# Optimization experiments

Hardware: AMD Instinct MI355X
Metric: run time of the kernel (lower is better)

## Reference

```python
import functools
import math
import jax
import jax.numpy as jnp
from jax import lax

D_MODEL = 1024
BATCH = 2
SEQ = 8192
DEPTH = 2

GRID_W = 64
CTX_LEN = 256
ROPE_THETA = 10000.0
NORM_EPS = 1e-6
NEG_INF = -1e30
BLOCK = 128
WINDOW = 128

A_HEADS = 8
A_KV_HEADS = 2
A_HEAD_DIM = 64
B_HEADS = 4
B_QK_DIM = 64
B_V_DIM = 2 * B_QK_DIM
A_Q_W = A_HEADS * A_HEAD_DIM
A_KV_W = A_KV_HEADS * A_HEAD_DIM
B_QK_W = B_HEADS * 2 * B_QK_DIM
B_V_W = B_HEADS * B_V_DIM
AB_Q_W = A_Q_W + B_QK_W
AB_IN_W = AB_Q_W + 2 * A_KV_W + B_QK_W + B_V_W
AB_OUT_W = A_Q_W + B_V_W

C_HEADS = 16
C_Q_LORA = 384
C_KV_LORA = 256
C_NOPE = 64
C_ROPE = 32
C_V = 64
C_IN_W = C_Q_LORA + C_KV_LORA + C_ROPE
C_OUT_W = C_HEADS * C_V

FFN_HIDDEN = ((8 * D_MODEL + 3 * 256 - 1) // (3 * 256)) * 256

N_EVEN = (DEPTH + 1) // 2
N_ODD = DEPTH // 2

F32 = jnp.float32


def rmsnorm(x, g):
    xf = x.astype(F32)
    y = xf * lax.rsqrt(jnp.mean(xf * xf, axis=-1, keepdims=True) + NORM_EPS)
    return (y * g.astype(F32)).astype(x.dtype)


def modulate(xn, shift, scale):
    return xn * (1.0 + scale) + shift


def joint_softmax(*logits):
    m = functools.reduce(jnp.maximum, [s.max(axis=-1, keepdims=True) for s in logits])
    e = [jnp.exp(s - m) for s in logits]
    inv = 1.0 / functools.reduce(jnp.add, [t.sum(axis=-1, keepdims=True) for t in e])
    return [t * inv for t in e]


def axial_rope_tables(rows, rot_dim):
    row = jnp.repeat(jnp.arange(rows, dtype=F32), GRID_W)
    col = jnp.tile(jnp.arange(GRID_W, dtype=F32), rows)
    axis_dim = rot_dim // 2
    inv_freq = ROPE_THETA ** (-jnp.arange(0, axis_dim, 2, dtype=F32) / axis_dim)
    ang = jnp.concatenate([row[:, None] * inv_freq, col[:, None] * inv_freq], axis=-1)
    return jnp.cos(ang), jnp.sin(ang)


def apply_axial_rope(x, tab):
    cos, sin = tab
    quarter = x.shape[-1] // 4
    xr, xc = jnp.split(x.astype(F32), 2, axis=-1)

    def rot(u, cs, sn):
        u1, u2 = jnp.split(u, 2, axis=-1)
        return jnp.concatenate([u1 * cs - u2 * sn, u2 * cs + u1 * sn], axis=-1)

    out = jnp.concatenate([
        rot(xr, cos[:, None, :quarter], sin[:, None, :quarter]),
        rot(xc, cos[:, None, quarter:], sin[:, None, quarter:])], axis=-1)
    return out.astype(x.dtype)


def to_blocks(t):
    b, n = t.shape[:2]
    return jnp.moveaxis(t.reshape(b, n // BLOCK, BLOCK, *t.shape[2:]), 1, 0)


def from_blocks(t):
    t = jnp.moveaxis(t, 0, 1)
    return t.reshape(t.shape[0], -1, *t.shape[3:])


def swiglu(h, w13, w2):
    gate, up = jnp.split(h @ w13, 2, axis=-1)
    return (jax.nn.silu(gate) * up) @ w2


def lambda_init(layer_idx):
    return 0.8 - 0.6 * math.exp(-0.3 * layer_idx)


def window_gqa_latent(q, k, v, k_ctx, v_ctx, sink):
    bsz, n, _, dh = q.shape
    nb = n // BLOCK
    g = A_HEADS // A_KV_HEADS
    scale = dh ** -0.5
    qb = q.reshape(bsz, nb, BLOCK, A_KV_HEADS, g, dh)

    def band(t):
        tp = jnp.pad(t, ((0, 0), (BLOCK, BLOCK), (0, 0), (0, 0)))
        tp = tp.reshape(bsz, nb + 2, BLOCK, A_KV_HEADS, dh)
        return jnp.concatenate([tp[:, :-2], tp[:, 1:-1], tp[:, 2:]], axis=2)

    kb, vb = band(k), band(v)
    s_loc = jnp.einsum('bnqhgd,bnkhd->bhgnqk', qb, kb).astype(F32) * scale
    s_ctx = jnp.einsum('bnqhgd,bchd->bhgnqc', qb, k_ctx).astype(F32) * scale
    qi = jnp.arange(BLOCK)[:, None]
    kj = jnp.arange(3 * BLOCK)[None, :]
    key_pos = (jnp.arange(nb)[:, None, None] - 1) * BLOCK + kj[None]
    valid = (jnp.abs(kj - BLOCK - qi) <= WINDOW)[None] & (key_pos >= 0) & (key_pos < n)
    s_loc = jnp.where(valid, s_loc, NEG_INF)
    s_sink = sink.astype(F32).reshape(1, A_KV_HEADS, g, 1, 1, 1)
    p_loc, p_ctx, _ = joint_softmax(s_loc, s_ctx, s_sink)
    o = (jnp.einsum('bhgnqk,bnkhd->bnqhgd', p_loc.astype(v.dtype), vb)
         + jnp.einsum('bhgnqc,bchd->bnqhgd', p_ctx.astype(v.dtype), v_ctx))
    return o.reshape(bsz, n, A_HEADS * dh)


def gqa_ctx(q, k, v, sink):
    bsz, t, _, dh = q.shape
    g = A_HEADS // A_KV_HEADS
    qg = q.reshape(bsz, t, A_KV_HEADS, g, dh)
    s = jnp.einsum('bqhgd,bkhd->bhgqk', qg, k).astype(F32) * dh ** -0.5
    p, _ = joint_softmax(s, sink.astype(F32).reshape(1, A_KV_HEADS, g, 1, 1))
    o = jnp.einsum('bhgqk,bkhd->bqhgd', p.astype(v.dtype), v)
    return o.reshape(bsz, t, A_HEADS * dh)


def diff_attend(q, kv_parts, lam):
    scale = q.shape[-1] ** -0.5
    logits = [jnp.einsum('bqhmd,bkhmd->bmhqk', q, k).astype(F32) * scale for k, _ in kv_parts]
    probs = joint_softmax(*logits)
    outs = [jnp.einsum('bhqk,bkhd->bqhd', (p[:, 0] - lam * p[:, 1]).astype(v.dtype), v)
            for p, (_, v) in zip(probs, kv_parts)]
    return functools.reduce(jnp.add, outs)


def diff_out(o, subln_g, lam_init):
    b, t = o.shape[:2]
    return (rmsnorm(o, subln_g) * (1.0 - lam_init)).reshape(b, t, -1)


def ab_queries(p_q):
    b, t = p_q.shape[:2]
    qa = p_q[..., :A_Q_W].reshape(b, t, A_HEADS, A_HEAD_DIM)
    qb = p_q[..., A_Q_W:].reshape(b, t, B_HEADS, 2, B_QK_DIM)
    return qa, qb


def ab_keys_values(p_kv):
    b, t = p_kv.shape[:2]
    o1 = A_KV_W
    o2 = 2 * A_KV_W
    o3 = o2 + B_QK_W
    ka = p_kv[..., :o1].reshape(b, t, A_KV_HEADS, A_HEAD_DIM)
    va = p_kv[..., o1:o2].reshape(b, t, A_KV_HEADS, A_HEAD_DIM)
    kb = p_kv[..., o2:o3].reshape(b, t, B_HEADS, 2, B_QK_DIM)
    vb = p_kv[..., o3:].reshape(b, t, B_HEADS, B_V_DIM)
    return ka, va, kb, vb


def rope_diff(t, tab):
    b, n = t.shape[:2]
    return apply_axial_rope(t.reshape(b, n, B_HEADS * 2, B_QK_DIM), tab).reshape(t.shape)


def mixer_ab(hx, hc, w_in, w_out, sink, lam_vec, subln_g, lam_init, tab, ctx_queries):
    p = hx @ w_in
    qa, qb = ab_queries(p[..., :AB_Q_W])
    ka, va, kb, vb = ab_keys_values(p[..., AB_Q_W:])
    qa, ka = apply_axial_rope(qa, tab), apply_axial_rope(ka, tab)
    qb, kb = rope_diff(qb, tab), rope_diff(kb, tab)
    if ctx_queries:
        pc = hc @ w_in
        cqa, cqb = ab_queries(pc[..., :AB_Q_W])
        cka, cva, ckb, cvb = ab_keys_values(pc[..., AB_Q_W:])
    else:
        cka, cva, ckb, cvb = ab_keys_values(hc @ w_in[:, AB_Q_W:])
    lv = lam_vec.astype(F32)
    lam = jnp.exp(jnp.sum(lv[0] * lv[1])) - jnp.exp(jnp.sum(lv[2] * lv[3])) + lam_init

    oa = window_gqa_latent(qa, ka, va, cka, cva, sink)
    ob = from_blocks(lax.map(lambda qblk: diff_attend(qblk, [(kb, vb), (ckb, cvb)], lam),
                             to_blocks(qb)))
    yx = jnp.concatenate([oa, diff_out(ob, subln_g, lam_init)], axis=-1) @ w_out
    if not ctx_queries:
        return yx, None
    oca = gqa_ctx(cqa, cka, cva, sink)
    ocb = diff_out(diff_attend(cqb, [(ckb, cvb)], lam), subln_g, lam_init)
    yc = jnp.concatenate([oca, ocb], axis=-1) @ w_out
    return yx, yc


def mla_queries(p_q, q_norm_g, wq_b):
    b, t = p_q.shape[:2]
    q = (rmsnorm(p_q, q_norm_g) @ wq_b).reshape(b, t, C_HEADS, C_NOPE + C_ROPE)
    return q[..., :C_NOPE], q[..., C_NOPE:]


def mla_keys_values(p_kv, kv_norm_g, wkv_b):
    b, t = p_kv.shape[:2]
    kv_lat, k_rope = p_kv[..., :C_KV_LORA], p_kv[..., C_KV_LORA:]
    kv = (rmsnorm(kv_lat, kv_norm_g) @ wkv_b).reshape(b, t, C_HEADS, C_NOPE + C_V)
    return kv[..., :C_NOPE], k_rope, kv[..., C_NOPE:]


def mla_attend(q_nope, q_rope, kv_parts):
    scale = (C_NOPE + C_ROPE) ** -0.5
    logits = [(jnp.einsum('bqhd,bkhd->bhqk', q_nope, kn)
               + jnp.einsum('bqhr,bkr->bhqk', q_rope, kr)).astype(F32) * scale
              for kn, kr, _ in kv_parts]
    probs = joint_softmax(*logits)
    outs = [jnp.einsum('bhqk,bkhd->bqhd', p.astype(v.dtype), v) for p, (_, _, v) in zip(probs, kv_parts)]
    return functools.reduce(jnp.add, outs)


def mixer_mla(hx, hc, w_in, q_norm_g, kv_norm_g, wq_b, wkv_b, w_out, tab, ctx_queries):
    bsz, n, _ = hx.shape
    p = hx @ w_in
    qn, qr = mla_queries(p[..., :C_Q_LORA], q_norm_g, wq_b)
    kn, kr, v = mla_keys_values(p[..., C_Q_LORA:], kv_norm_g, wkv_b)
    qr = apply_axial_rope(qr, tab)
    kr = apply_axial_rope(kr[:, :, None, :], tab)[:, :, 0, :]
    if ctx_queries:
        pc = hc @ w_in
        cqn, cqr = mla_queries(pc[..., :C_Q_LORA], q_norm_g, wq_b)
        ckn, ckr, cv = mla_keys_values(pc[..., C_Q_LORA:], kv_norm_g, wkv_b)
    else:
        ckn, ckr, cv = mla_keys_values(hc @ w_in[:, C_Q_LORA:], kv_norm_g, wkv_b)
    o = from_blocks(lax.map(lambda qs: mla_attend(qs[0], qs[1], [(kn, kr, v), (ckn, ckr, cv)]),
                            (to_blocks(qn), to_blocks(qr))))
    yx = o.reshape(bsz, n, C_OUT_W) @ w_out
    if not ctx_queries:
        return yx, None
    oc = mla_attend(cqn, cqr, [(ckn, ckr, cv)])
    yc = oc.reshape(bsz, hc.shape[1], C_OUT_W) @ w_out
    return yx, yc


def setup_inputs(seed: int = 0) -> dict:
    key = jax.random.key(seed)
    ks = jax.random.split(key, 20)

    def nrm(k, shape, scale):
        return jax.random.normal(k, shape, F32) * scale

    d = D_MODEL
    return {
        'x': nrm(ks[0], (BATCH, SEQ, d), 1.0),
        'c': nrm(ks[1], (BATCH, d), 1.0),
        'ctx': nrm(ks[2], (BATCH, CTX_LEN, d), 1.0),
        'c_ctx': nrm(ks[3], (d,), 1.0),
        'ada_w': nrm(ks[4], (DEPTH, d, 6 * d), 0.5 * d ** -0.5),
        'ada_b': nrm(ks[5], (DEPTH, 6 * d), 0.01),
        'norm_g': 1.0 + nrm(ks[6], (DEPTH, 4, d), 0.05),
        'ffn_w13': nrm(ks[7], (DEPTH, d, 2 * FFN_HIDDEN), d ** -0.5),
        'ffn_w2': nrm(ks[8], (DEPTH, FFN_HIDDEN, d), FFN_HIDDEN ** -0.5),
        'ab_w_in': nrm(ks[9], (N_EVEN, d, AB_IN_W), d ** -0.5),
        'ab_w_out': nrm(ks[10], (N_EVEN, AB_OUT_W, d), AB_OUT_W ** -0.5),
        'ab_sink': nrm(ks[11], (N_EVEN, A_HEADS), 0.5),
        'diff_lambda': nrm(ks[12], (N_EVEN, 4, B_QK_DIM), 0.1),
        'diff_subln_g': 1.0 + nrm(ks[13], (N_EVEN, B_V_DIM), 0.05),
        'mla_w_in': nrm(ks[14], (N_ODD, d, C_IN_W), d ** -0.5),
        'mla_q_norm_g': 1.0 + nrm(ks[15], (N_ODD, C_Q_LORA), 0.05),
# ... rest of the reference not shown
```

## Files before the change

### kernel.hip

```cpp
#include <hip/hip_runtime.h>
#include <hip/hip_cooperative_groups.h>
#include <cstdio>
#include <cstdint>
namespace cg = cooperative_groups;
#ifndef MK_PER_PHASE
#define MK_PER_PHASE 0
#endif
namespace pg8 {
#define PG8_LAS __attribute__((address_space(3)))
typedef unsigned short bf16_t;
typedef short bf16x8 __attribute__((ext_vector_type(8)));
typedef float f32x4 __attribute__((ext_vector_type(4)));
typedef unsigned u32x4 __attribute__((ext_vector_type(4)));
constexpr int BM = 256, BK = 64, HALF = 128, HTB = HALF * BK * 2  , STAGE_BYTES = 8 * HTB, NXCD = 8, WGM = 8;

__host__ __device__ __forceinline__ int lds_byte(int r, int c) { const int st = (r >> 4) * 2 + (c >> 5), rr = r & 15, cc = c & 31, ob = rr * 64 + cc * 2; return st * 1024 + (ob ^ (((ob >> 9) & 1) << 5)); }
__host__ __device__ __forceinline__ void stage_rc(int b, int& R, int& C) { const int st = b / 1024, sb = b % 1024, swz = sb ^ (((sb >> 9) & 1) << 5); R = (st >> 1) * 16 + swz / 64; C = (st & 1) * 32 + (swz % 64) / 2; }
__host__ __device__ __forceinline__ int perm32(int rho) { const int n = rho >> 4, i = rho & 15; return 8 * (i >> 2) + 4 * n + (i & 3); }

struct Unit { int pm, pn; };
struct Gemm { const bf16_t* A; const bf16_t* Bt; int M, N, K, lda; };

struct StaticOrder {
    int nM, nN, nwg, G, c;
// ... 358 lines not shown
};

template <class Epi>
DI void run_gemm(LAS unsigned char* lds, const bf16_t* A, int lda, const bf16_t* Bt, int M, int N, int K, const Epi& E) {
    int bx_ = blockIdx.x; asm volatile("" : "+s"(bx_));
    asm volatile("" : "+s"(M), "+s"(N), "+s"(K), "+s"(lda));
    pg8::Gemm g{A, Bt, M, N, K, lda}; pg8::StaticOrder S; S.init(M, N, (int)gridDim.x, bx_);
    pg8::gemm_phase<Epi, pg8::StaticOrder, true, true>(lds, g, S, E);
}

namespace att {
using bf16x8 = __attribute__((ext_vector_type(8))) short;
using s16x4 = __attribute__((ext_vector_type(4))) short;
using f32x16 = __attribute__((ext_vector_type(16))) float;
#define SBAR() __builtin_amdgcn_sched_barrier(0)
#ifndef ATT_MSUM_ALL
#define ATT_MSUM_ALL 1
#endif
#define LBAR() asm volatile("s_waitcnt lgkmcnt(0)\n\ts_barrier" ::: "memory")
constexpr float THR = 11.5f, NEGBIG = -1e30f;
DI int crow(int r, int hi) { return (r & 3) + 8 * (r >> 2) + 4 * hi; }
DI unsigned cvtpk(float lo, float hi) { unsigned r; asm volatile("v_cvt_pk_bf16_f32 %0, %1, %2" : "=v"(r) : "v"(lo), "v"(hi)); return r; }
DI int kswz64(int row, int colB) { return row * 128 + (colB ^ (((row >> 1) & 7) << 4)); }
DI int kswz32(int row, int chunk) { return row * 64 + ((chunk ^ ((row >> 2) & 3)) << 4); }

DI void partialSM(f32x16& p0, f32x16& p1, float& m_reg, float& alpha) {
    if (__builtin_expect(!__all(m_reg == 0.f), 0)) {
#pragma unroll
        for (int r = 0; r < 16; ++r) { p0[r] -= m_reg; p1[r] -= m_reg; }
    }
    float pmax = p0[0];
#pragma unroll
    for (int r = 1; r < 16; ++r) pmax = fmaxf(pmax, p0[r]);
#pragma unroll
    for (int r = 0; r < 16; ++r) pmax = fmaxf(pmax, p1[r]);
    { auto rr = __builtin_amdgcn_permlane32_swap(__float_as_uint(pmax), __float_as_uint(pmax), false, false);
      pmax = fmaxf(__uint_as_float(rr[0]), __uint_as_float(rr[1])); }
    alpha = 1.f;
    if (__builtin_expect(!__all(pmax <= THR), 0)) {
        const float dl = fmaxf(pmax, 0.f); m_reg += dl; alpha = __builtin_amdgcn_exp2f(-dl);
#pragma unroll
        for (int r = 0; r < 16; ++r) { p0[r] -= dl; p1[r] -= dl; }
    }
#pragma unroll
    for (int r = 0; r < 16; ++r) p0[r] = __builtin_amdgcn_exp2f(p0[r]);
}
template <bool VSUM>
DI void finishSM(f32x16& p0, f32x16& p1, float alpha, float& l_reg, bf16x8& pa0, bf16x8& pa1, bf16x8& pa2, bf16x8& pa3) {
#pragma unroll
    for (int r = 0; r < 16; ++r) p1[r] = __builtin_amdgcn_exp2f(p1[r]);
    if constexpr (VSUM) {
        float ps = 0;
#pragma unroll
        for (int r = 0; r < 16; ++r) ps += p0[r];
#pragma unroll
        for (int r = 0; r < 16; ++r) ps += p1[r];
        { auto rr = __builtin_amdgcn_permlane32_swap(__float_as_uint(ps), __float_as_uint(ps), false, false);
          ps = __uint_as_float(rr[0]) + __uint_as_float(rr[1]); }
        l_reg = l_reg * alpha + ps;
    }
#define PK4(P, BASE, OUT) do { unsigned a0 = cvtpk(P[BASE + 0], P[BASE + 1]), a1 = cvtpk(P[BASE + 2], P[BASE + 3]);   \
    unsigned b0 = cvtpk(P[BASE + 4], P[BASE + 5]), b1 = cvtpk(P[BASE + 6], P[BASE + 7]);                              \
    auto r0 = __builtin_amdgcn_permlane32_swap(a0, b0, false, false); auto r1 = __builtin_amdgcn_permlane32_swap(a1, b1, false, false); \
    u32x4 w = {r0[0], r1[0], r0[1], r1[1]}; OUT = __builtin_bit_cast(bf16x8, w); } while (0)
    PK4(p0, 0, pa0); PK4(p0, 8, pa1); PK4(p1, 0, pa2); PK4(p1, 8, pa3);
#undef PK4
}
template <int DK2>
DI void qkt(f32x16& p0, f32x16& p1, const char* K1b, const char* K2b, const bf16x8* qr, int r32, int hi) {
    p0 = f32x16{}; p1 = f32x16{};
#pragma unroll
    for (int d0 = 0; d0 < 4; ++d0) { const int cb = d0 * 32 + hi * 16;
        const bf16x8 b0 = *reinterpret_cast<const bf16x8*>(K1b + kswz64(r32, cb));
        const bf16x8 b1 = *reinterpret_cast<const bf16x8*>(K1b + kswz64(32 + r32, cb));
        p0 = __builtin_amdgcn_mfma_f32_32x32x16_bf16(b0, qr[d0], p0, 0, 0, 0);
// ... 16 lines not shown
template <int NC> DI int v_st(int k, int c) { const int kk = (k & ~0xC) | ((k & 4) << 1) | ((k & 8) >> 1); return ((kk >> 3) * NC + (c >> 5)) * 512 + ((kk & 7) * 32 + (c & 31)) * 2; }
DI int v_rd_base(int lane) { return ((lane & 3) << 3) | (((lane >> 2) & 3) << 6) | (((lane >> 4) & 1) << 5) | (((lane >> 5) & 1) << 8); }
template <int OFF> DI s16x4 tr_read(int vb) { s16x4 r; asm volatile("ds_read_b64_tr_b16 %0, %1 offset:%2" : "=&v"(r) : "v"(vb), "i"(OFF) : "memory"); return r; }
template <int NC, int D0> DI void pv_one(f32x16& od, int vb, bf16x8 pa0, bf16x8 pa1, bf16x8 pa2, bf16x8 pa3) {
    constexpr int KS = 2 * NC * 512, HF = NC * 512, B0 = D0 * 512;
    const s16x4 l0 = tr_read<B0 + 0 * KS>(vb), h0 = tr_read<B0 + 0 * KS + HF>(vb), l1 = tr_read<B0 + 1 * KS>(vb), h1 = tr_read<B0 + 1 * KS + HF>(vb);
    const s16x4 l2 = tr_read<B0 + 2 * KS>(vb), h2 = tr_read<B0 + 2 * KS + HF>(vb), l3 = tr_read<B0 + 3 * KS>(vb), h3 = tr_read<B0 + 3 * KS + HF>(vb);
    asm volatile("s_waitcnt lgkmcnt(0)" ::: "memory"); SBAR();
#define PKV(L, H) (bf16x8){L[0], L[1], L[2], L[3], H[0], H[1], H[2], H[3]}
    od = __builtin_amdgcn_mfma_f32_32x32x16_bf16(pa0, PKV(l0, h0), od, 0, 0, 0);
    od = __builtin_amdgcn_mfma_f32_32x32x16_bf16(pa1, PKV(l1, h1), od, 0, 0, 0);
    od = __builtin_amdgcn_mfma_f32_32x32x16_bf16(pa2, PKV(l2, h2), od, 0, 0, 0);
    od = __builtin_amdgcn_mfma_f32_32x32x16_bf16(pa3, PKV(l3, h3), od, 0, 0, 0);
#undef PKV
}
DI void lsum_mfma(f32x16& ls, bf16x8 pa0, bf16x8 pa1, bf16x8 pa2, bf16x8 pa3) {
    const bf16x8 ones = {0x3F80, 0x3F80, 0x3F80, 0x3F80, 0x3F80, 0x3F80, 0x3F80, 0x3F80};
    ls = __builtin_amdgcn_mfma_f32_32x32x16_bf16(pa0, ones, ls, 0, 0, 0); ls = __builtin_amdgcn_mfma_f32_32x32x16_bf16(pa1, ones, ls, 0, 0, 0);
    ls = __builtin_amdgcn_mfma_f32_32x32x16_bf16(pa2, ones, ls, 0, 0, 0); ls = __builtin_amdgcn_mfma_f32_32x32x16_bf16(pa3, ones, ls, 0, 0, 0);
}
template <int NC> DI void pv_all(f32x16* o, int vb, bf16x8 pa0, bf16x8 pa1, bf16x8 pa2, bf16x8 pa3) {
    pv_one<NC, 0>(o[0], vb, pa0, pa1, pa2, pa3); pv_one<NC, 1>(o[1], vb, pa0, pa1, pa2, pa3);
    if constexpr (NC == 4) { pv_one<NC, 2>(o[2], vb, pa0, pa1, pa2, pa3); pv_one<NC, 3>(o[3], vb, pa0, pa1, pa2, pa3); }
}

struct Job {
    const bf16_t* Q; int ldq;
    const bf16_t* K1; int ldk1;
    const bf16_t* K2; int ldk2;
    const bf16_t* V; int ldv;
    int row1, nt1, row2, nt2;
    int win, qpos0, kpos0;
    float m0, l0;
    int omode;
    bf16_t* Ob; int ldo;
    float* Of; int ldf;
    float lam; const float* subg;
};

template <int DK2, int DV>
DI void unit(const Job& J, char* lds) {
    constexpr int NC = DV / 32, NQ = (64 + DK2) / 16;
    constexpr int KB1 = 8192, KB2 = 4096, VBY = 64 * DV * 2;
    int tid = threadIdx.x; asm volatile("" : "+v"(tid));
    const int wid = tid >> 6, lane = tid & 63, r32 = lane & 31, hi = lane >> 5;
    char* K1s = lds; char* K2s = lds + 3 * KB1; char* Vs = lds + 3 * KB1 + 3 * KB2;
    float* wsf = (float*)(lds + 3 * KB1 + 3 * KB2 + 3 * VBY) + wid * 64; float* li_l = wsf; float* al_l = wsf + 32;
    constexpr bool MSUM = (ATT_MSUM_ALL || NC == 2);
    float m_reg = J.m0, l_reg = J.l0; f32x16 o[NC]; bf16x8 qr[NQ]; f32x16 lsum;
#pragma unroll
    for (int d = 0; d < NC; ++d) o[d] = f32x16{};
#pragma unroll
    for (int r = 0; r < 16; ++r) lsum[r] = J.l0;
    const bf16_t* Qw = J.Q + (size_t)(wid * 32 + r32) * J.ldq + hi * 8;
#pragma unroll
    for (int d0 = 0; d0 < NQ; ++d0) qr[d0] = *reinterpret_cast<const bf16x8*>(Qw + d0 * 16);
    const int kr = tid >> 3, kc = (tid & 7) * 8;
    const int k2r = (tid >> 2) & 63, k2c = (tid & 3) * 8;
    const int vr = (DV == 64) ? (tid >> 3) : (tid >> 4), vc = (DV == 64) ? (tid & 7) * 8 : (tid & 15) * 8;
    const int k1off = kswz64(kr, kc * 2), k2off = kswz32(k2r, tid & 3);
    const int vst0 = v_st<NC>(vr, vc), vst1 = v_st<NC>(32 + vr, vc);
    const int vb0 = (int)(uintptr_t)Vs + v_rd_base(lane);
    const int NT = J.nt1 + J.nt2;
    const int qp = J.qpos0 + wid * 32 + r32;
    struct { bf16x8 k1, k2, v0, v1; } sr_[2];
#define TROW(t) ((t) < J.nt1 ? J.row1 + 64 * (t) : J.row2 + 64 * ((t) - J.nt1))
#define SLOAD(i, t) do { const size_t rw_ = (size_t)TROW(t); \
        sr_[i].k1 = *reinterpret_cast<const bf16x8*>(J.K1 + (rw_ + kr) * J.ldk1 + kc); \
        if (DK2 > 0 && tid < 256) sr_[i].k2 = *reinterpret_cast<const bf16x8*>(J.K2 + (rw_ + k2r) * J.ldk2 + k2c); \
        sr_[i].v0 = *reinterpret_cast<const bf16x8*>(J.V + (rw_ + vr) * J.ldv + vc); \
        if (DV == 128) sr_[i].v1 = *reinterpret_cast<const bf16x8*>(J.V + (rw_ + 32 + vr) * J.ldv + vc); } while (0)
#define SWRITE(b, i) do { *reinterpret_cast<bf16x8*>(K1s + (b) * KB1 + k1off) = sr_[i].k1; \
        if (DK2 > 0 && tid < 256) *reinterpret_cast<bf16x8*>(K2s + (b) * KB2 + k2off) = sr_[i].k2; \
        *reinterpret_cast<bf16x8*>(Vs + (b) * VBY + vst0) = sr_[i].v0; \
        if (DV == 128) *reinterpret_cast<bf16x8*>(Vs + (b) * VBY + vst1) = sr_[i].v1; } while (0)
#define RESC(a) do { if (__any((a) < 1.f)) { if (hi == 0) al_l[r32] = (a); asm volatile("s_waitcnt lgkmcnt(0)" ::: "memory"); \
        _Pragma("unroll") for (int d = 0; d < NC; ++d) _Pragma("unroll") for (int r = 0; r < 16; ++r) o[d][r] *= al_l[crow(r, hi)]; \
        if (MSUM) { _Pragma("unroll") for (int r = 0; r < 16; ++r) lsum[r] *= al_l[crow(r, hi)]; } } } while (0)
#define MASK(P0, P1, t) do { if (J.win && (t) < J.nt1) wmask(P0, P1, J.kpos0 + 64 * (t), qp, hi); } while (0)
    f32x16 pA0, pA1, pB0, pB1; float alA, alB; bf16x8 pa0, pa1, pa2, pa3;
    int s_prev = 0, s_cur = 1, s_next = 2;
#define ROT3() do { const int t_ = s_prev; s_prev = s_cur; s_cur = s_next; s_next = t_; } while (0)
    SLOAD(0, 0); SWRITE(0, 0); LBAR();
    qkt<DK2>(pA0, pA1, K1s, K2s, qr, r32, hi); MASK(pA0, pA1, 0); partialSM(pA0, pA1, m_reg, alA);
    SLOAD(1, 1); if (2 < NT) SLOAD(0, 2);
    SWRITE(1, 1); RESC(alA); LBAR();
    for (int j = 1; j + 1 < NT; j += 2) {
        SBAR(); qkt<DK2>(pB0, pB1, K1s + s_cur * KB1, K2s + s_cur * KB2, qr, r32, hi); MASK(pB0, pB1, j);
        finishSM<!MSUM>(pA0, pA1, alA, l_reg, pa0, pa1, pa2, pa3); SBAR();
        SLOAD(1, j + 2); SBAR();
        pv_all<NC>(o, vb0 + s_prev * VBY, pa0, pa1, pa2, pa3); if (MSUM) lsum_mfma(lsum, pa0, pa1, pa2, pa3); partialSM(pB0, pB1, m_reg, alB);
        SWRITE(s_next, 0);
        RESC(alB); LBAR(); ROT3();
        SBAR(); qkt<DK2>(pA0, pA1, K1s + s_cur * KB1, K2s + s_cur * KB2, qr, r32, hi); MASK(pA0, pA1, j + 1);
        finishSM<!MSUM>(pB0, pB1, alB, l_reg, pa0, pa1, pa2, pa3); SBAR();
        if (j + 3 < NT) SLOAD(0, j + 3); SBAR();
        pv_all<NC>(o, vb0 + s_prev * VBY, pa0, pa1, pa2, pa3); if (MSUM) lsum_mfma(lsum, pa0, pa1, pa2, pa3); partialSM(pA0, pA1, m_reg, alA);
        SWRITE(s_next, 1);
        RESC(alA); LBAR(); ROT3();
    }
    SBAR(); qkt<DK2>(pB0, pB1, K1s + s_cur * KB1, K2s + s_cur * KB2, qr, r32, hi); MASK(pB0, pB1, NT - 1);
    finishSM<!MSUM>(pA0, pA1, alA, l_reg, pa0, pa1, pa2, pa3); SBAR();
    pv_all<NC>(o, vb0 + s_prev * VBY, pa0, pa1, pa2, pa3); if (MSUM) lsum_mfma(lsum, pa0, pa1, pa2, pa3); partialSM(pB0, pB1, m_reg, alB);
    RESC(alB);
    finishSM<!MSUM>(pB0, pB1, alB, l_reg, pa0, pa1, pa2, pa3); SBAR();
    pv_all<NC>(o, vb0 + s_cur * VBY, pa0, pa1, pa2, pa3); if (MSUM) lsum_mfma(lsum, pa0, pa1, pa2, pa3);
    LBAR();
#undef ROT3
    if (hi == 0) li_l[r32] = l_reg; asm volatile("s_waitcnt lgkmcnt(0)" ::: "memory");
    int tide = tid; asm volatile("" : "+v"(tide));
    const int r32e = tide & 31, hie = (tide >> 5) & 1, wide = tide >> 6;
    float rli[16];
#pragma unroll
    for (int r = 0; r < 16; ++r) rli[r] = MSUM ? 1.0f / lsum[r] : 1.0f / li_l[crow(r, hie)];
    if (J.omode == 0) {
        bf16_t* Ow = J.Ob + (unsigned)((wide * 32 + 4 * hie) * J.ldo + r32e);
#pragma unroll
        for (int r = 0; r < 16; ++r) { const unsigned ro = (unsigned)(((r & 3) + 8 * (r >> 2)) * J.ldo);
#pragma unroll
            for (int d0 = 0; d0 < NC; ++d0) Ow[ro + d0 * 32] = (bf16_t)(cvtpk(o[d0][r] * rli[r], 0.f) & 0xffffu); }
    } else if (J.omode == 1) {
        float* Ow = J.Of + (unsigned)((wide * 32 + 4 * hie) * J.ldf + r32e);
#pragma unroll
        for (int r = 0; r < 16; ++r) { const unsigned ro = (unsigned)(((r & 3) + 8 * (r >> 2)) * J.ldf);
#pragma unroll
            for (int d0 = 0; d0 < NC; ++d0) Ow[ro + d0 * 32] = o[d0][r] * rli[r]; }
    } else {
        const float* Fw = J.Of + (unsigned)((wide * 32 + 4 * hie) * J.ldf + r32e); bf16_t* Ow = J.Ob + (unsigned)((wide * 32 + 4 * hie) * J.ldo + r32e);
        float gv[NC];
// ... 141 lines not shown
            const int l = item / 96, n0 = (item % 96) * 64, c = lane, ks = wave;
            const float* W = A.in[4] + (size_t)l * 1024 * 6144 + n0 + c;
            float a0 = 0.f, a1 = 0.f, a2 = 0.f;
#pragma unroll 8
            for (int k = ks * 128; k < ks * 128 + 128; ++k) { const float w = W[(size_t)k * 6144]; a0 += sv[k] * w; a1 += sv[1024 + k] * w; a2 += sv[2048 + k] * w; }
            red[(ks * 3 + 0) * 64 + c] = a0; red[(ks * 3 + 1) * 64 + c] = a1; red[(ks * 3 + 2) * 64 + c] = a2;
            __syncthreads();
            if (tid < 192) { const int g = tid >> 6, cc = tid & 63; float s = A.in[5][l * 6144 + n0 + cc];
#pragma unroll
                for (int k8 = 0; k8 < 8; ++k8) s += red[(k8 * 3 + g) * 64 + cc];
                ((float*)(ws + OFF_MOD))[(size_t)(l * 3 + g) * 6144 + n0 + cc] = s; }
            __syncthreads();
        }
        __syncthreads();
    }
    if (bx == 0) { unsigned* bw = (unsigned*)(ws + OFF_BAR); for (int i = tid; i < XCD_BAR_WORDS; i += NTHR) bw[i] = 0u; }
    if (bx == G - 1) {
        float* tab = (float*)(ws + OFF_TAB_AB); float* tabc = (float*)(ws + OFF_TAB_C);
        for (int e = tid; e < 2048; e += NTHR) { const int pos = e >> 4, i = e & 15; float c, s; sincos_acc((float)pos * INVF_AB[i], c, s); tab[2 * e] = c; tab[2 * e + 1] = s; }
        for (int e = tid; e < 1024; e += NTHR) { const int pos = e >> 3, i = e & 7; float c, s; sincos_acc((float)pos * INVF_C[i], c, s); tabc[2 * e] = c; tabc[2 * e + 1] = s; }
    }
    { u32x4* z = (u32x4*)(ws + W_MIN + (size_t)672 * 1024 * 2); const u32x4 zero = {0u, 0u, 0u, 0u};
      for (int i = bx * NTHR + tid; i < 96 * 1024 * 2 / 16; i += G * NTHR) z[i] = zero; }
    {
        LAS float* scr = (LAS float*)(lds + wave * 16384);
        const int gw = bx * NWAVES + wave, ngw = G * NWAVES;
        constexpr int I1 = 16 * 72, I2 = 16 * 32, I3 = 16 * 176, I4 = 44 * 32, I5 = 16 * 21, I6 = 6 * 48, I7 = 4 * 64, I8 = 16 * 32;
        constexpr int NITEMS = I1 + I2 + 2 * I3 + 2 * I4 + I5 + I6 + I7 + I8;
        for (int it = gw; it < NITEMS; it += ngw) {
            int r = it;
            if (r < I1) { const int kb = r / 72, nb = r % 72; transpose_item(A.in[9], 2304, 64 * kb, 32 * nb, (bf16_t*)(ws + W_ABIN), 1024, 32 * nb, scr, lane); continue; } r -= I1;
// ... 19 lines not shown
    const float lam = __expf(wave_sum(lv[lane] * lv[64 + lane])) - __expf(wave_sum(lv[128 + lane] * lv[192 + lane])) + 0.2f;
    const float* subg = A.in[13];
#ifndef NO_B
    for (int pu = bx; pu < 256 + 8; pu += G) {
        int b, hb, qrow0, ctxq;
        if (pu < 256) { const int x = pu & 7; b = x >> 2; hb = x & 3; qrow0 = b * SEQ + (pu >> 3) * 256; ctxq = 0; }
        else { const int x = pu - 256; b = x >> 2; hb = x & 3; qrow0 = RL + b * CTXL; ctxq = 1; }
#pragma unroll 1
        for (int mh = 0; mh < 2; ++mh) {
            att::Job J;
            J.Q = PQ + (size_t)qrow0 * ABW + 512 + hb * 128 + mh * 64; J.ldq = ABW;
            J.K1 = PQ + 1280 + hb * 128 + mh * 64; J.ldk1 = ABW; J.K2 = PQ; J.ldk2 = ABW;
            J.V = PQ + 1792 + hb * 128; J.ldv = ABW;
            if (ctxq) { J.row1 = RL + b * CTXL; J.nt1 = 4; J.row2 = 0; J.nt2 = 0; }
            else { J.row1 = b * SEQ; J.nt1 = SEQ / 64; J.row2 = RL + b * CTXL; J.nt2 = 4; }
            J.win = 0; J.qpos0 = 0; J.kpos0 = 0; J.m0 = 0.f; J.l0 = 0.f;
            J.omode = mh ? 2 : 1;
            J.Ob = OA + (size_t)qrow0 * DM + 512 + hb * 128; J.ldo = DM;
            J.Of = OD + (size_t)qrow0 * 512 + hb * 128; J.ldf = 512;
            J.lam = lam; J.subg = subg;
            att::unit<0, 128>(J, lds);
        }
    }
#endif
#ifndef NO_A
    for (int u = bx; u < 512 + 16; u += G) {
        att::Job J; int b, h, qrow0;
        if (u < 512) {
            const int qb = u & 31; h = (u >> 5) & 7; b = u >> 8; qrow0 = b * SEQ + qb * 256;
            const int k0 = qb * 256 - 128 < 0 ? 0 : qb * 256 - 128, k1 = qb * 256 + 384 > SEQ ? SEQ : qb * 256 + 384;
            J.row1 = b * SEQ + k0; J.nt1 = (k1 - k0) / 64; J.row2 = RL + b * CTXL; J.nt2 = 4; J.win = 1; J.qpos0 = qb * 256; J.kpos0 = k0;
        } else {
            const int x = u - 512; b = x >> 3; h = x & 7; qrow0 = RL + b * CTXL;
            J.row1 = RL + b * CTXL; J.nt1 = 4; J.row2 = 0; J.nt2 = 0; J.win = 0; J.qpos0 = 0; J.kpos0 = 0;
        }
        J.Q = PQ + (size_t)qrow0 * ABW + h * 64; J.ldq = ABW;
        J.K1 = PQ + 1024 + (h >> 2) * 64; J.ldk1 = ABW; J.K2 = PQ; J.ldk2 = ABW;
        J.V = PQ + 1152 + (h >> 2) * 64; J.ldv = ABW;
        J.m0 = 0.f; J.l0 = __expf(A.in[11][h]); J.omode = 0;
        J.Ob = OA + (size_t)qrow0 * DM + h * 64; J.ldo = DM; J.Of = OD; J.ldf = 512; J.lam = 0.f; J.subg = subg;
        att::unit<0, 64>(J, lds);
    }
#endif
}
DI void attn_mla_phase(const Args& A, char* lds) {
    int bx_ = blockIdx.x; asm volatile("" : "+s"(bx_));
    unsigned char* ws = A.ws; const int G = gridDim.x, bx = bx_;
    const bf16_t* Q1 = (const bf16_t*)(ws + OFF_YR); const bf16_t* KV = (const bf16_t*)(ws + OFF_BIG); const bf16_t* KR = (const bf16_t*)(ws + OFF_KR);
    bf16_t* OA = (bf16_t*)(ws + OFF_HXR);
    for (int u = bx; u < 1024; u += G) {
        const int i = u >> 8, cc = u & 255, bh = i * 8 + (cc & 7), qb = cc >> 3, b = bh >> 4, h = bh & 15, qrow0 = b * SEQ + qb * 256;
        att::Job J;
        J.Q = Q1 + (size_t)qrow0 * 1536 + h * 96; J.ldq = 1536;
        J.K1 = KV + h * 128; J.ldk1 = 2048; J.K2 = KR; J.ldk2 = 32; J.V = KV + h * 128 + 64; J.ldv = 2048;
        J.row1 = b * SEQ; J.nt1 = SEQ / 64; J.row2 = RL + b * CTXL; J.nt2 = 4; J.win = 0; J.qpos0 = 0; J.kpos0 = 0;
        J.m0 = 0.f; J.l0 = 0.f; J.omode = 0;
        J.Ob = OA + (size_t)qrow0 * DM + h * 64; J.ldo = DM; J.Of = nullptr; J.ldf = 0; J.lam = 0.f; J.subg = nullptr;
        att::unit<32, 64>(J, lds);
    }
}

DI int fresh_bx() { int b = blockIdx.x; asm volatile("" : "+s"(b)); return b; }
constexpr int N_PHASES = 18;
typedef const __attribute__((address_space(4))) Args* KArgsP;
DI Args load_args() {
#if defined(__HIP_DEVICE_COMPILE__)
    KArgsP p = (KArgsP)__builtin_amdgcn_kernarg_segment_ptr(); asm volatile("" : "+s"(p)); return *p;
#else
    return Args{};
#endif
}
// ... 6 lines not shown
}
__global__ void __launch_bounds__(NTHR, 2) dit_fwd(Args A_) {
    extern __shared__ __attribute__((aligned(16))) unsigned char lds_raw[];
    LAS unsigned char* lds = (LAS unsigned char*)lds_raw;
#ifndef DISMASK
#define DISMASK 0
#endif
#define EN(n) (!((DISMASK >> (n)) & 1))
#ifndef REPMASK
#define REPMASK 0
#endif
#define REP(n) _Pragma("unroll 1") for (int rep_ = 0; rep_ < ((((REPMASK) >> (n)) & 1) ? 2 : 1); ++rep_)
#define IN(k) phase_in(k)
    if (threadIdx.x < 2) ((volatile LAS unsigned*)(lds + LDS_ST_OFF))[threadIdx.x] = 0u;
    __syncthreads();
#define SEAM(k) do { if (IN(k) && IN((k) + 1)) { if ((k) == 0) { cg::this_grid().sync(); const Args Ab = load_args(); (void)xcd_barrier_post((unsigned*)(Ab.ws + OFF_BAR), (volatile LAS unsigned*)(lds + LDS_ST_OFF)); } \
    else { const Args Ab = load_args(); XcdBarrier bar_; bar_.bar = (unsigned*)(Ab.ws + OFF_BAR); bar_.x = xb_xcc_id(); bar_.st = (volatile LAS unsigned*)(lds + LDS_ST_OFF); xcd_barrier(bar_); } } } while (0)
#define FRESH() const Args A = load_args(); unsigned char* ws = A.ws; (void)ws; int tid_ = threadIdx.x; asm volatile("" : "+v"(tid_)); \
    const int lane = tid_ & 63, ngw = (int)gridDim.x * NWAVES, gw = fresh_bx() * NWAVES + __builtin_amdgcn_readfirstlane(tid_ >> 6); (void)lane; (void)gw; (void)ngw; \
    float* mod = (float*)(ws + OFF_MOD); bf16_t* HX = (bf16_t*)(ws + OFF_HXR); float* Y = (float*)(ws + OFF_YR); float* XSC = (float*)(ws + OFF_XSC); const float* normg = A.in[6]; \
    (void)mod; (void)HX; (void)Y; (void)XSC; (void)normg

    if (IN(0) && EN(0)) REP(0) { FRESH(); prologue_phase(A, lds); } SEAM(0);
    if (IN(1) && EN(1)) REP(1) {
        FRESH(); RowOp P{A.in[0], A.in[2], nullptr, nullptr, nullptr, nullptr, nullptr, normg, mod + 0 * 1024, mod + 1 * 1024, HX, RT};
        rowop_phase(P, gw, ngw, lane);
    } SEAM(1);
#pragma unroll 1
    for (int l = 0; l < 2; ++l) {
        const int pb = l == 0 ? 4 : 13;
        if (l == 0) {
            if (IN(2) && EN(2)) REP(2) { FRESH(); EpiQKV E{(bf16_t*)(ws + OFF_BIG), (const float*)(ws + OFF_TAB_AB)}; run_gemm(lds, HX, DM, (const bf16_t*)(ws + W_ABIN), RT, ABW, DM, E); } SEAM(2);
// ... 37 lines not shown
        int dev = 0, cus = 0, per_cu = 0;
        if (hipGetDevice(&dev) != hipSuccess || hipDeviceGetAttribute(&cus, hipDeviceAttributeMultiprocessorCount, dev) != hipSuccess) { grid = -1; return; }
        if (hipFuncSetAttribute((const void*)dit_fwd, hipFuncAttributeMaxDynamicSharedMemorySize, LDS_BYTES) != hipSuccess) { fprintf(stderr, "kernel_launch: hipFuncSetAttribute failed\n"); grid = -1; return; }
        if (hipOccupancyMaxActiveBlocksPerMultiprocessor(&per_cu, (const void*)dit_fwd, NTHR, LDS_BYTES) != hipSuccess || per_cu < 1) { fprintf(stderr, "kernel_launch: occupancy query says %d\n", per_cu); per_cu = 1; }
        (void)hipGetLastError();
        grid = cus * per_cu;
    }
    if (grid < 0) return;
    Args a{};
    for (int i = 0; i < 20; ++i) a.in[i] = (const float*)d_in[i];
    a.out = (float*)d_out; a.ws = (unsigned char*)d_ws;
#if MK_PER_PHASE
    for (int p = 0; p < N_PHASES; ++p) { a.ph_lo = p; a.ph_hi = p + 1; hipLaunchKernelGGL(dit_fwd, dim3(grid), dim3(NTHR), LDS_BYTES, stream, a); }
#else
    a.ph_lo = 0; a.ph_hi = N_PHASES;
    void* args[] = {&a};
    hipError_t e = hipLaunchCooperativeKernel((const void*)dit_fwd, dim3(grid), dim3(NTHR), args, LDS_BYTES, stream);
    if (e != hipSuccess) fprintf(stderr, "cooperative launch failed: %s (grid %d)\n", hipGetErrorString(e), grid);
#endif
}
```

Before: 2.678 ms.

## Rework attention softmax to running max, two-stage buffering, and host-zeroed barrier

The attention loop moves from a three-slot rotating LDS ring to fixed two-slot double buffering, adding extra barriers before each shared write. The online softmax now uses a conventional running max initialised to -inf or the sink logit, instead of a fixed zero offset with a threshold. It also drops the MFMA-based row-sum path in favour of a VALU sum. The grid-wide sync after the prologue is removed: barrier words are zeroed by a host memset before launch and the first seam uses the XCD barrier. Together these cut LDS use, MFMA work and one grid sync, at the cost of less load/compute overlap and extra block barriers.

Result: no change. 2.638 ms (-1.5%).

```diff
diff --git a/kernel.hip b/kernel.hip
--- a/kernel.hip
+++ b/kernel.hip
@@ -396,9 +396,6 @@
 using s16x4 = __attribute__((ext_vector_type(4))) short;
 using f32x16 = __attribute__((ext_vector_type(16))) float;
 #define SBAR() __builtin_amdgcn_sched_barrier(0)
-#ifndef ATT_MSUM_ALL
-#define ATT_MSUM_ALL 1
-#endif
 #define LBAR() asm volatile("s_waitcnt lgkmcnt(0)\n\ts_barrier" ::: "memory")
 constexpr float THR = 11.5f, NEGBIG = -1e30f;
 DI int crow(int r, int hi) { return (r & 3) + 8 * (r >> 2) + 4 * hi; }
@@ -406,11 +403,7 @@
 DI int kswz64(int row, int colB) { return row * 128 + (colB ^ (((row >> 1) & 7) << 4)); }
 DI int kswz32(int row, int chunk) { return row * 64 + ((chunk ^ ((row >> 2) & 3)) << 4); }
 
-DI void partialSM(f32x16& p0, f32x16& p1, float& m_reg, float& alpha) {
-    if (__builtin_expect(!__all(m_reg == 0.f), 0)) {
-#pragma unroll
-        for (int r = 0; r < 16; ++r) { p0[r] -= m_reg; p1[r] -= m_reg; }
-    }
+DI void partialSM(f32x16& p0, f32x16& p1, float& m_reg, float& mn, float& alpha) {
     float pmax = p0[0];
 #pragma unroll
     for (int r = 1; r < 16; ++r) pmax = fmaxf(pmax, p0[r]);
@@ -418,29 +411,24 @@
     for (int r = 0; r < 16; ++r) pmax = fmaxf(pmax, p1[r]);
     { auto rr = __builtin_amdgcn_permlane32_swap(__float_as_uint(pmax), __float_as_uint(pmax), false, false);
       pmax = fmaxf(__uint_as_float(rr[0]), __uint_as_float(rr[1])); }
-    alpha = 1.f;
-    if (__builtin_expect(!__all(pmax <= THR), 0)) {
-        const float dl = fmaxf(pmax, 0.f); m_reg += dl; alpha = __builtin_amdgcn_exp2f(-dl);
-#pragma unroll
-        for (int r = 0; r < 16; ++r) { p0[r] -= dl; p1[r] -= dl; }
-    }
+    if (__builtin_expect(__all(pmax - m_reg <= THR), 1)) { mn = m_reg; alpha = 1.f; }
+    else { mn = fmaxf(m_reg, pmax); alpha = __builtin_amdgcn_exp2f(m_reg - mn); m_reg = mn; }
+#pragma unroll
+    for (int r = 0; r < 16; ++r) { p0[r] = p0[r] - mn; p1[r] = p1[r] - mn; }
 #pragma unroll
     for (int r = 0; r < 16; ++r) p0[r] = __builtin_amdgcn_exp2f(p0[r]);
 }
-template <bool VSUM>
 DI void finishSM(f32x16& p0, f32x16& p1, float alpha, float& l_reg, bf16x8& pa0, bf16x8& pa1, bf16x8& pa2, bf16x8& pa3) {
 #pragma unroll
     for (int r = 0; r < 16; ++r) p1[r] = __builtin_amdgcn_exp2f(p1[r]);
-    if constexpr (VSUM) {
-        float ps = 0;
-#pragma unroll
-        for (int r = 0; r < 16; ++r) ps += p0[r];
-#pragma unroll
-        for (int r = 0; r < 16; ++r) ps += p1[r];
-        { auto rr = __builtin_amdgcn_permlane32_swap(__float_as_uint(ps), __float_as_uint(ps), false, false);
-          ps = __uint_as_float(rr[0]) + __uint_as_float(rr[1]); }
-        l_reg = l_reg * alpha + ps;
-    }
+    float ps = 0;
+#pragma unroll
+    for (int r = 0; r < 16; ++r) ps += p0[r];
+#pragma unroll
+    for (int r = 0; r < 16; ++r) ps += p1[r];
+    { auto rr = __builtin_amdgcn_permlane32_swap(__float_as_uint(ps), __float_as_uint(ps), false, false);
+      ps = __uint_as_float(rr[0]) + __uint_as_float(rr[1]); }
+    l_reg = l_reg * alpha + ps;
 #define PK4(P, BASE, OUT) do { unsigned a0 = cvtpk(P[BASE + 0], P[BASE + 1]), a1 = cvtpk(P[BASE + 2], P[BASE + 3]);   \
     unsigned b0 = cvtpk(P[BASE + 4], P[BASE + 5]), b1 = cvtpk(P[BASE + 6], P[BASE + 7]);                              \
     auto r0 = __builtin_amdgcn_permlane32_swap(a0, b0, false, false); auto r1 = __builtin_amdgcn_permlane32_swap(a1, b1, false, false); \
@@ -487,11 +475,6 @@
     od = __builtin_amdgcn_mfma_f32_32x32x16_bf16(pa3, PKV(l3, h3), od, 0, 0, 0);
 #undef PKV
 }
-DI void lsum_mfma(f32x16& ls, bf16x8 pa0, bf16x8 pa1, bf16x8 pa2, bf16x8 pa3) {
-    const bf16x8 ones = {0x3F80, 0x3F80, 0x3F80, 0x3F80, 0x3F80, 0x3F80, 0x3F80, 0x3F80};
-    ls = __builtin_amdgcn_mfma_f32_32x32x16_bf16(pa0, ones, ls, 0, 0, 0); ls = __builtin_amdgcn_mfma_f32_32x32x16_bf16(pa1, ones, ls, 0, 0, 0);
-    ls = __builtin_amdgcn_mfma_f32_32x32x16_bf16(pa2, ones, ls, 0, 0, 0); ls = __builtin_amdgcn_mfma_f32_32x32x16_bf16(pa3, ones, ls, 0, 0, 0);
-}
 template <int NC> DI void pv_all(f32x16* o, int vb, bf16x8 pa0, bf16x8 pa1, bf16x8 pa2, bf16x8 pa3) {
     pv_one<NC, 0>(o[0], vb, pa0, pa1, pa2, pa3); pv_one<NC, 1>(o[1], vb, pa0, pa1, pa2, pa3);
     if constexpr (NC == 4) { pv_one<NC, 2>(o[2], vb, pa0, pa1, pa2, pa3); pv_one<NC, 3>(o[3], vb, pa0, pa1, pa2, pa3); }
@@ -517,14 +500,11 @@
     constexpr int KB1 = 8192, KB2 = 4096, VBY = 64 * DV * 2;
     int tid = threadIdx.x; asm volatile("" : "+v"(tid));
     const int wid = tid >> 6, lane = tid & 63, r32 = lane & 31, hi = lane >> 5;
-    char* K1s = lds; char* K2s = lds + 3 * KB1; char* Vs = lds + 3 * KB1 + 3 * KB2;
-    float* wsf = (float*)(lds + 3 * KB1 + 3 * KB2 + 3 * VBY) + wid * 64; float* li_l = wsf; float* al_l = wsf + 32;
-    constexpr bool MSUM = (ATT_MSUM_ALL || NC == 2);
-    float m_reg = J.m0, l_reg = J.l0; f32x16 o[NC]; bf16x8 qr[NQ]; f32x16 lsum;
+    char* K1s = lds; char* K2s = lds + 2 * KB1; char* Vs = lds + 2 * KB1 + 2 * KB2;
+    float* wsf = (float*)(lds + 2 * KB1 + 2 * KB2 + 2 * VBY) + wid * 64; float* li_l = wsf; float* al_l = wsf + 32;
+    float m_reg = J.m0, l_reg = J.l0; f32x16 o[NC]; bf16x8 qr[NQ];
 #pragma unroll
     for (int d = 0; d < NC; ++d) o[d] = f32x16{};
-#pragma unroll
-    for (int r = 0; r < 16; ++r) lsum[r] = J.l0;
     const bf16_t* Qw = J.Q + (size_t)(wid * 32 + r32) * J.ldq + hi * 8;
 #pragma unroll
     for (int d0 = 0; d0 < NQ; ++d0) qr[d0] = *reinterpret_cast<const bf16x8*>(Qw + d0 * 16);
@@ -548,44 +528,39 @@
         *reinterpret_cast<bf16x8*>(Vs + (b) * VBY + vst0) = sr_[i].v0; \
         if (DV == 128) *reinterpret_cast<bf16x8*>(Vs + (b) * VBY + vst1) = sr_[i].v1; } while (0)
 #define RESC(a) do { if (__any((a) < 1.f)) { if (hi == 0) al_l[r32] = (a); asm volatile("s_waitcnt lgkmcnt(0)" ::: "memory"); \
-        _Pragma("unroll") for (int d = 0; d < NC; ++d) _Pragma("unroll") for (int r = 0; r < 16; ++r) o[d][r] *= al_l[crow(r, hi)]; \
-        if (MSUM) { _Pragma("unroll") for (int r = 0; r < 16; ++r) lsum[r] *= al_l[crow(r, hi)]; } } } while (0)
+        _Pragma("unroll") for (int d = 0; d < NC; ++d) _Pragma("unroll") for (int r = 0; r < 16; ++r) o[d][r] *= al_l[crow(r, hi)]; } } while (0)
 #define MASK(P0, P1, t) do { if (J.win && (t) < J.nt1) wmask(P0, P1, J.kpos0 + 64 * (t), qp, hi); } while (0)
-    f32x16 pA0, pA1, pB0, pB1; float alA, alB; bf16x8 pa0, pa1, pa2, pa3;
-    int s_prev = 0, s_cur = 1, s_next = 2;
-#define ROT3() do { const int t_ = s_prev; s_prev = s_cur; s_cur = s_next; s_next = t_; } while (0)
+    f32x16 pA0, pA1, pB0, pB1; float mnA, mnB, alA, alB; bf16x8 pa0, pa1, pa2, pa3;
     SLOAD(0, 0); SWRITE(0, 0); LBAR();
-    qkt<DK2>(pA0, pA1, K1s, K2s, qr, r32, hi); MASK(pA0, pA1, 0); partialSM(pA0, pA1, m_reg, alA);
+    qkt<DK2>(pA0, pA1, K1s, K2s, qr, r32, hi); MASK(pA0, pA1, 0); partialSM(pA0, pA1, m_reg, mnA, alA);
     SLOAD(1, 1); if (2 < NT) SLOAD(0, 2);
-    SWRITE(1, 1); RESC(alA); LBAR();
+    SWRITE(1, 1); LBAR();
     for (int j = 1; j + 1 < NT; j += 2) {
-        SBAR(); qkt<DK2>(pB0, pB1, K1s + s_cur * KB1, K2s + s_cur * KB2, qr, r32, hi); MASK(pB0, pB1, j);
-        finishSM<!MSUM>(pA0, pA1, alA, l_reg, pa0, pa1, pa2, pa3); SBAR();
+        SBAR(); qkt<DK2>(pB0, pB1, K1s + KB1, K2s + KB2, qr, r32, hi); MASK(pB0, pB1, j);
+        finishSM(pA0, pA1, alA, l_reg, pa0, pa1, pa2, pa3); SBAR();
         SLOAD(1, j + 2); SBAR();
-        pv_all<NC>(o, vb0 + s_prev * VBY, pa0, pa1, pa2, pa3); if (MSUM) lsum_mfma(lsum, pa0, pa1, pa2, pa3); partialSM(pB0, pB1, m_reg, alB);
-        SWRITE(s_next, 0);
-        RESC(alB); LBAR(); ROT3();
-        SBAR(); qkt<DK2>(pA0, pA1, K1s + s_cur * KB1, K2s + s_cur * KB2, qr, r32, hi); MASK(pA0, pA1, j + 1);
-        finishSM<!MSUM>(pB0, pB1, alB, l_reg, pa0, pa1, pa2, pa3); SBAR();
+        pv_all<NC>(o, vb0, pa0, pa1, pa2, pa3); partialSM(pB0, pB1, m_reg, mnB, alB);
+        LBAR(); SWRITE(0, 0);
+        RESC(alB); LBAR();
+        SBAR(); qkt<DK2>(pA0, pA1, K1s, K2s, qr, r32, hi); MASK(pA0, pA1, j + 1);
+        finishSM(pB0, pB1, alB, l_reg, pa0, pa1, pa2, pa3); SBAR();
         if (j + 3 < NT) SLOAD(0, j + 3); SBAR();
-        pv_all<NC>(o, vb0 + s_prev * VBY, pa0, pa1, pa2, pa3); if (MSUM) lsum_mfma(lsum, pa0, pa1, pa2, pa3); partialSM(pA0, pA1, m_reg, alA);
-        SWRITE(s_next, 1);
-        RESC(alA); LBAR(); ROT3();
-    }
-    SBAR(); qkt<DK2>(pB0, pB1, K1s + s_cur * KB1, K2s + s_cur * KB2, qr, r32, hi); MASK(pB0, pB1, NT - 1);
-    finishSM<!MSUM>(pA0, pA1, alA, l_reg, pa0, pa1, pa2, pa3); SBAR();
-    pv_all<NC>(o, vb0 + s_prev * VBY, pa0, pa1, pa2, pa3); if (MSUM) lsum_mfma(lsum, pa0, pa1, pa2, pa3); partialSM(pB0, pB1, m_reg, alB);
-    RESC(alB);
-    finishSM<!MSUM>(pB0, pB1, alB, l_reg, pa0, pa1, pa2, pa3); SBAR();
-    pv_all<NC>(o, vb0 + s_cur * VBY, pa0, pa1, pa2, pa3); if (MSUM) lsum_mfma(lsum, pa0, pa1, pa2, pa3);
-    LBAR();
-#undef ROT3
+        pv_all<NC>(o, vb0 + VBY, pa0, pa1, pa2, pa3); partialSM(pA0, pA1, m_reg, mnA, alA);
+        LBAR(); SWRITE(1, 1);
+        RESC(alA); LBAR();
+    }
+    SBAR(); qkt<DK2>(pB0, pB1, K1s + KB1, K2s + KB2, qr, r32, hi); MASK(pB0, pB1, NT - 1);
+    finishSM(pA0, pA1, alA, l_reg, pa0, pa1, pa2, pa3); SBAR();
+    pv_all<NC>(o, vb0, pa0, pa1, pa2, pa3); partialSM(pB0, pB1, m_reg, mnB, alB);
+    LBAR(); RESC(alB);
+    finishSM(pB0, pB1, alB, l_reg, pa0, pa1, pa2, pa3); SBAR();
+    pv_all<NC>(o, vb0 + VBY, pa0, pa1, pa2, pa3);
     if (hi == 0) li_l[r32] = l_reg; asm volatile("s_waitcnt lgkmcnt(0)" ::: "memory");
     int tide = tid; asm volatile("" : "+v"(tide));
     const int r32e = tide & 31, hie = (tide >> 5) & 1, wide = tide >> 6;
     float rli[16];
 #pragma unroll
-    for (int r = 0; r < 16; ++r) rli[r] = MSUM ? 1.0f / lsum[r] : 1.0f / li_l[crow(r, hie)];
+    for (int r = 0; r < 16; ++r) rli[r] = 1.0f / li_l[crow(r, hie)];
     if (J.omode == 0) {
         bf16_t* Ow = J.Ob + (unsigned)((wide * 32 + 4 * hie) * J.ldo + r32e);
 #pragma unroll
@@ -757,7 +732,6 @@
         }
         __syncthreads();
     }
-    if (bx == 0) { unsigned* bw = (unsigned*)(ws + OFF_BAR); for (int i = tid; i < XCD_BAR_WORDS; i += NTHR) bw[i] = 0u; }
     if (bx == G - 1) {
         float* tab = (float*)(ws + OFF_TAB_AB); float* tabc = (float*)(ws + OFF_TAB_C);
         for (int e = tid; e < 2048; e += NTHR) { const int pos = e >> 4, i = e & 15; float c, s; sincos_acc((float)pos * INVF_AB[i], c, s); tab[2 * e] = c; tab[2 * e + 1] = s; }
@@ -807,7 +781,7 @@
             J.V = PQ + 1792 + hb * 128; J.ldv = ABW;
             if (ctxq) { J.row1 = RL + b * CTXL; J.nt1 = 4; J.row2 = 0; J.nt2 = 0; }
             else { J.row1 = b * SEQ; J.nt1 = SEQ / 64; J.row2 = RL + b * CTXL; J.nt2 = 4; }
-            J.win = 0; J.qpos0 = 0; J.kpos0 = 0; J.m0 = 0.f; J.l0 = 0.f;
+            J.win = 0; J.qpos0 = 0; J.kpos0 = 0; J.m0 = att::NEGBIG; J.l0 = 0.f;
             J.omode = mh ? 2 : 1;
             J.Ob = OA + (size_t)qrow0 * DM + 512 + hb * 128; J.ldo = DM;
             J.Of = OD + (size_t)qrow0 * 512 + hb * 128; J.ldf = 512;
@@ -830,7 +804,7 @@
         J.Q = PQ + (size_t)qrow0 * ABW + h * 64; J.ldq = ABW;
         J.K1 = PQ + 1024 + (h >> 2) * 64; J.ldk1 = ABW; J.K2 = PQ; J.ldk2 = ABW;
         J.V = PQ + 1152 + (h >> 2) * 64; J.ldv = ABW;
-        J.m0 = 0.f; J.l0 = __expf(A.in[11][h]); J.omode = 0;
+        J.m0 = A.in[11][h] * LOG2E; J.l0 = 1.f; J.omode = 0;
         J.Ob = OA + (size_t)qrow0 * DM + h * 64; J.ldo = DM; J.Of = OD; J.ldf = 512; J.lam = 0.f; J.subg = subg;
         att::unit<0, 64>(J, lds);
     }
@@ -847,7 +821,7 @@
         J.Q = Q1 + (size_t)qrow0 * 1536 + h * 96; J.ldq = 1536;
         J.K1 = KV + h * 128; J.ldk1 = 2048; J.K2 = KR; J.ldk2 = 32; J.V = KV + h * 128 + 64; J.ldv = 2048;
         J.row1 = b * SEQ; J.nt1 = SEQ / 64; J.row2 = RL + b * CTXL; J.nt2 = 4; J.win = 0; J.qpos0 = 0; J.kpos0 = 0;
-        J.m0 = 0.f; J.l0 = 0.f; J.omode = 0;
+        J.m0 = att::NEGBIG; J.l0 = 0.f; J.omode = 0;
         J.Ob = OA + (size_t)qrow0 * DM + h * 64; J.ldo = DM; J.Of = nullptr; J.ldf = 0; J.lam = 0.f; J.subg = nullptr;
         att::unit<32, 64>(J, lds);
     }
@@ -884,8 +858,9 @@
 #define IN(k) phase_in(k)
     if (threadIdx.x < 2) ((volatile LAS unsigned*)(lds + LDS_ST_OFF))[threadIdx.x] = 0u;
     __syncthreads();
-#define SEAM(k) do { if (IN(k) && IN((k) + 1)) { if ((k) == 0) { cg::this_grid().sync(); const Args Ab = load_args(); (void)xcd_barrier_post((unsigned*)(Ab.ws + OFF_BAR), (volatile LAS unsigned*)(lds + LDS_ST_OFF)); } \
-    else { const Args Ab = load_args(); XcdBarrier bar_; bar_.bar = (unsigned*)(Ab.ws + OFF_BAR); bar_.x = xb_xcc_id(); bar_.st = (volatile LAS unsigned*)(lds + LDS_ST_OFF); xcd_barrier(bar_); } } } while (0)
+    if (phase_in(0) && phase_in(1)) { const Args Ab = load_args(); (void)xcd_barrier_post((unsigned*)(Ab.ws + OFF_BAR), (volatile LAS unsigned*)(lds + LDS_ST_OFF)); }
+    if (phase_in(-7)) cg::this_grid().sync();
+#define SEAM(k) do { if (IN(k) && IN((k) + 1)) { const Args Ab = load_args(); XcdBarrier bar_; bar_.bar = (unsigned*)(Ab.ws + OFF_BAR); bar_.x = xb_xcc_id(); bar_.st = (volatile LAS unsigned*)(lds + LDS_ST_OFF); xcd_barrier(bar_); } } while (0)
 #define FRESH() const Args A = load_args(); unsigned char* ws = A.ws; (void)ws; int tid_ = threadIdx.x; asm volatile("" : "+v"(tid_)); \
     const int lane = tid_ & 63, ngw = (int)gridDim.x * NWAVES, gw = fresh_bx() * NWAVES + __builtin_amdgcn_readfirstlane(tid_ >> 6); (void)lane; (void)gw; (void)ngw; \
     float* mod = (float*)(ws + OFF_MOD); bf16_t* HX = (bf16_t*)(ws + OFF_HXR); float* Y = (float*)(ws + OFF_YR); float* XSC = (float*)(ws + OFF_XSC); const float* normg = A.in[6]; \
@@ -953,6 +928,7 @@
     for (int p = 0; p < N_PHASES; ++p) { a.ph_lo = p; a.ph_hi = p + 1; hipLaunchKernelGGL(dit_fwd, dim3(grid), dim3(NTHR), LDS_BYTES, stream, a); }
 #else
     a.ph_lo = 0; a.ph_hi = N_PHASES;
+    if (hipMemsetAsync((char*)d_ws + OFF_BAR, 0, XCD_BAR_WORDS * sizeof(unsigned), stream) != hipSuccess) { fprintf(stderr, "kernel_launch: memset of the barrier words failed\n"); return; }
     void* args[] = {&a};
     hipError_t e = hipLaunchCooperativeKernel((const void*)dit_fwd, dim3(grid), dim3(NTHR), args, LDS_BYTES, stream);
     if (e != hipSuccess) fprintf(stderr, "cooperative launch failed: %s (grid %d)\n", hipGetErrorString(e), grid);
```
